# Performance work log

Hardware: AMD Instinct MI355X
Metric: run time of the kernel (lower is better)

## Reference

```python
import math
import jax, jax.numpy as jnp
from jax import lax

D_MODEL = 2048
BATCH = 4
SEQ = 2048
DEPTH = 1
DEC_BATCH = 128
DEC_SEQ = 8

ML_HEADS = 4
ML_DK = 256
ML_DV = 512
ML_QK = ML_HEADS * ML_DK
ML_V = ML_HEADS * ML_DV
HG_HEADS = 8
HG_DK = 128
HG_DV = 256
HG_K = HG_HEADS * HG_DK
HG_V = HG_HEADS * HG_DV
D_FF = 4 * D_MODEL
CHUNK = 64
LN_EPS = 1e-5
DEEPNORM_ALPHA = (2.0 * DEPTH) ** 0.25
DEEPNORM_BETA = (8.0 * DEPTH) ** -0.25
SPLITS = (ML_QK, ML_QK, ML_V, ML_HEADS, ML_HEADS, ML_V, HG_K, HG_K, HG_V, HG_V, D_MODEL, D_MODEL)
D_IN = sum(SPLITS)


def _layernorm(x, g, b):
    xf = x.astype(jnp.float32)
    mu = jnp.mean(xf, axis=-1, keepdims=True)
    var = jnp.mean(jnp.square(xf - mu), axis=-1, keepdims=True)
    return ((xf - mu) * lax.rsqrt(var + LN_EPS) * g.astype(jnp.float32) + b.astype(jnp.float32)).astype(x.dtype)


def _split_chunks(a, nc, L):
    a = a.reshape(a.shape[:2] + (nc, L) + a.shape[3:])
    return jnp.moveaxis(a, 2, 0)


def _merge_chunks(h):
    h = jnp.moveaxis(h, 0, 2)
    return h.reshape(h.shape[:2] + (h.shape[2] * h.shape[3],) + h.shape[4:])


def _mlstm(q, k, v, ig, lf, C0, n0, m0):
    T = q.shape[2]
    L = math.gcd(T, CHUNK)
    nc = T // L
    causal = jnp.tril(jnp.ones((L, L), dtype=bool))

    def step(carry, xs):
        C, n, m = carry
        qc, kc, vc, igc, lfc = xs
        b = jnp.cumsum(lfc, axis=-1)
        logd = b[..., :, None] - b[..., None, :] + igc[..., None, :]
        logd = jnp.where(causal, logd, -jnp.inf)
        inter = b + m[..., None]
        m_t = jnp.maximum(inter, jnp.max(logd, axis=-1))
        d = jnp.exp(logd - m_t[..., None])
        w_inter = jnp.exp(inter - m_t)
        s = jnp.einsum('bhtk,bhsk->bhts', qc, kc) * d
        num = jnp.einsum('bhts,bhsv->bhtv', s, vc) + w_inter[..., None] * jnp.einsum('bhtk,bhkv->bhtv', qc, C)
        den = jnp.sum(s, axis=-1) + w_inter * jnp.einsum('bhtk,bhk->bht', qc, n)
        h = num / jnp.maximum(jnp.abs(den), jnp.exp(-m_t))[..., None]
        m_new = m_t[..., -1]
        w_end = jnp.exp(b[..., -1:] - b + igc - m_new[..., None])
        decay = jnp.exp(b[..., -1] + m - m_new)
        C_new = decay[..., None, None] * C + jnp.einsum('bhs,bhsk,bhsv->bhkv', w_end, kc, vc)
        n_new = decay[..., None] * n + jnp.einsum('bhs,bhsk->bhk', w_end, kc)
        return (C_new, n_new, m_new), h

    xs = (_split_chunks(q, nc, L), _split_chunks(k, nc, L), _split_chunks(v, nc, L),
          _split_chunks(ig, nc, L), _split_chunks(lf, nc, L))
    (C, n, m), h = lax.scan(step, (C0, n0, m0), xs)
    return _merge_chunks(h), C, n, m


def _hgrn2(q, lf, kin, i, S0):
    T = q.shape[2]
    L = math.gcd(T, CHUNK)
    nc = T // L
    causal = jnp.tril(jnp.ones((L, L), dtype=bool))

    def step(S, xs):
        qc, lfc, kc, ic = xs
        G = jnp.cumsum(lfc, axis=2)
        rel = G[:, :, :, None, :] - G[:, :, None, :, :]
        rel = jnp.where(causal[:, :, None], rel, -jnp.inf)
        a = jnp.sum(qc[:, :, :, None, :] * jnp.exp(rel) * kc[:, :, None, :, :], axis=-1)
        o = jnp.einsum('bhts,bhsv->bhtv', a, ic) + jnp.einsum('bhtk,bhkv->bhtv', qc * jnp.exp(G), S)
        G_end = G[:, :, -1]
        S_new = jnp.exp(G_end)[..., None] * S + jnp.einsum('bhsk,bhsv->bhkv', kc * jnp.exp(G_end[:, :, None] - G), ic)
        return S_new, o

    xs = (_split_chunks(q, nc, L), _split_chunks(lf, nc, L), _split_chunks(kin, nc, L), _split_chunks(i, nc, L))
    S, o = lax.scan(step, S0, xs)
    return _merge_chunks(o), S


def _heads(a, n_heads):
    B, T, _ = a.shape
    return a.reshape(B, T, n_heads, -1).transpose(0, 2, 1, 3).astype(jnp.float32)


def _unheads(h):
    B, H, T, D = h.shape
    return h.transpose(0, 2, 1, 3).reshape(B, T, H * D)


def _layer(x, C0, n0, m0, S0, lb, w_in, b_ig, b_fg, ml_norm_g, hg_norm_g,
           w_branch_a, w_branch_b, w_out, ln1_g, ln1_b, w_up, w_down, ln2_g, ln2_b):
    f32 = jnp.float32
    offs = []
    acc = 0
    for s in SPLITS[:-1]:
        acc += s
        offs.append(acc)
    proj = jnp.einsum('btd,de->bte', x, w_in)
    (ml_q, ml_k, ml_v, ml_i, ml_f, ml_o, hg_q, hg_f, hg_i, hg_g, gate_a, gate_b) = jnp.split(proj, offs, axis=-1)

    q = _heads(ml_q, ML_HEADS)
    k = _heads(ml_k, ML_HEADS) * (ML_DK ** -0.5)
    v = _heads(ml_v, ML_HEADS)
    ig = (ml_i.astype(f32) + b_ig.astype(f32)).transpose(0, 2, 1)
    lf = jax.nn.log_sigmoid(ml_f.astype(f32) + b_fg.astype(f32)).transpose(0, 2, 1)
    h, C, n, m = _mlstm(q, k, v, ig, lf, C0.astype(f32), n0.astype(f32), m0.astype(f32))
    mu = jnp.mean(h, axis=-1, keepdims=True)
    var = jnp.mean(jnp.square(h - mu), axis=-1, keepdims=True)
    h = _unheads((h - mu) * lax.rsqrt(var + LN_EPS)) * ml_norm_g.astype(f32)
    branch_a = (h * jax.nn.sigmoid(ml_o.astype(f32))).astype(x.dtype)

    hq = _heads(hg_q, HG_HEADS)
    lbh = lb.reshape(HG_HEADS, 1, HG_DK)
    f = lbh + (1.0 - lbh) * jax.nn.sigmoid(_heads(hg_f, HG_HEADS))
    o, S = _hgrn2(hq, jnp.log(f), 1.0 - f, _heads(hg_i, HG_HEADS), S0.astype(f32))
    o = o * lax.rsqrt(jnp.mean(jnp.square(o), axis=-1, keepdims=True) + LN_EPS)
    o = _unheads(o) * hg_norm_g.astype(f32)
    branch_b = (o * jax.nn.silu(hg_g.astype(f32))).astype(x.dtype)

    ya = jnp.einsum('btv,vd->btd', branch_a, w_branch_a)
    yb = jnp.einsum('btv,vd->btd', branch_b, w_branch_b)
    merged = jax.nn.sigmoid(gate_a) * ya + jax.nn.sigmoid(gate_b) * yb
    mix = jnp.einsum('btd,de->bte', merged, w_out)
    x1 = _layernorm(DEEPNORM_ALPHA * x + mix, ln1_g, ln1_b)

    hid = jnp.square(jax.nn.relu(jnp.einsum('btd,df->btf', x1, w_up)))
    ff = jnp.einsum('btf,fd->btd', hid, w_down)
    y = _layernorm(DEEPNORM_ALPHA * x1 + ff, ln2_g, ln2_b)
    dt = x.dtype
    return y, C.astype(dt), n.astype(dt), m.astype(dt), S.astype(dt)


def setup_inputs(seed: int = 0) -> dict:
    key = jax.random.key(seed)
    ks = jax.random.split(key, 24)
    f32 = jnp.float32

    def nrm(k, shape, s):
        return jax.random.normal(k, shape, f32) * s

    return {
        "x_prompt": nrm(ks[0], (BATCH, SEQ, D_MODEL), 1.0),
        "x_sample": nrm(ks[1], (DEC_BATCH, DEC_SEQ, D_MODEL), 1.0),
        "state_mlstm_C": nrm(ks[2], (DEPTH, DEC_BATCH, ML_HEADS, ML_DK, ML_DV), 1.0),
        "state_mlstm_n": nrm(ks[3], (DEPTH, DEC_BATCH, ML_HEADS, ML_DK), 1.0),
        "state_mlstm_m": jax.random.uniform(ks[4], (DEPTH, DEC_BATCH, ML_HEADS), f32, 0.0, 3.0),
        "state_hgrn_S": nrm(ks[5], (DEPTH, DEC_BATCH, HG_HEADS, HG_DK, HG_DV), 1.0),
        "hg_lb_logits": nrm(ks[6], (DEPTH + 1, HG_K), 0.1),
        "w_in": nrm(ks[7], (DEPTH, D_MODEL, D_IN), D_MODEL ** -0.5),
        "b_ig": nrm(ks[8], (DEPTH, ML_HEADS), 0.1),
        "b_fg": jnp.linspace(3.0, 6.0, ML_HEADS, dtype=f32)[None, :] + nrm(ks[9], (DEPTH, ML_HEADS), 0.1),
        "ml_norm_g": 1.0 + nrm(ks[10], (DEPTH, ML_V), 0.05),
        "hg_norm_g": 1.0 + nrm(ks[11], (DEPTH, HG_V), 0.05),
        "w_branch_a": nrm(ks[12], (DEPTH, ML_V, D_MODEL), ML_V ** -0.5),
        "w_branch_b": nrm(ks[13], (DEPTH, HG_V, D_MODEL), HG_V ** -0.5),
        "w_out": nrm(ks[14], (DEPTH, D_MODEL, D_MODEL), DEEPNORM_BETA * D_MODEL ** -0.5),
        "ln1_g": 1.0 + nrm(ks[15], (DEPTH, D_MODEL), 0.05),
        "ln1_b": nrm(ks[16], (DEPTH, D_MODEL), 0.02),
        "w_up": nrm(ks[17], (DEPTH, D_MODEL, D_FF), D_MODEL ** -0.5),
        "w_down": nrm(ks[18], (DEPTH, D_FF, D_MODEL), DEEPNORM_BETA * D_FF ** -0.5),
        "ln2_g": 1.0 + nrm(ks[19], (DEPTH, D_MODEL), 0.05),
        "ln2_b": nrm(ks[20], (DEPTH, D_MODEL), 0.02),
    }


def reference(x_prompt, x_sample, state_mlstm_C, state_mlstm_n, state_mlstm_m, state_hgrn_S,
              hg_lb_logits, w_in, b_ig, b_fg, ml_norm_g, hg_norm_g, w_branch_a, w_branch_b, w_out,
              ln1_g, ln1_b, w_up, w_down, ln2_g, ln2_b):
    dt = x_prompt.dtype
    lb_all = jnp.cumsum(jax.nn.softmax(hg_lb_logits.astype(jnp.float32), axis=0), axis=0)
    xp, xs = x_prompt, x_sample
    Cp_l, np_l, mp_l, Sp_l = [], [], [], []
    Cs_l, ns_l, ms_l, Ss_l = [], [], [], []
    for l in range(DEPTH):
        params = (lb_all[l], w_in[l], b_ig[l], b_fg[l], ml_norm_g[l], hg_norm_g[l],
                  w_branch_a[l], w_branch_b[l], w_out[l], ln1_g[l], ln1_b[l], w_up[l], w_down[l], ln2_g[l], ln2_b[l])
        C0 = jnp.zeros((BATCH, ML_HEADS, ML_DK, ML_DV), dt)
        n0 = jnp.zeros((BATCH, ML_HEADS, ML_DK), dt)
        m0 = jnp.zeros((BATCH, ML_HEADS), dt)
        S0 = jnp.zeros((BATCH, HG_HEADS, HG_DK, HG_DV), dt)
        xp, Cp, n_p, mp, Sp = _layer(xp, C0, n0, m0, S0, *params)
        xs, Cs, n_s, ms, Ss = _layer(xs, state_mlstm_C[l], state_mlstm_n[l], state_mlstm_m[l], state_hgrn_S[l], *params)
        Cp_l.append(Cp); np_l.append(n_p); mp_l.append(mp); Sp_l.append(Sp)
        Cs_l.append(Cs); ns_l.append(n_s); ms_l.append(ms); Ss_l.append(Ss)
    return (xp, xs,
            jnp.stack(Cp_l), jnp.stack(np_l), jnp.stack(mp_l), jnp.stack(Sp_l),
            jnp.stack(Cs_l), jnp.stack(ns_l), jnp.stack(ms_l), jnp.stack(Ss_l))
```

## Files before the change

### kernel.hip

```cpp
#include <hip/hip_runtime.h>
#include <hip/hip_cooperative_groups.h>
#include <cstdio>
#include <cstdint>
namespace cg = cooperative_groups;

#define LAS __attribute__((address_space(3)))
typedef unsigned short bf16_t;
typedef short bf16x8 __attribute__((ext_vector_type(8)));
typedef short bf16x4 __attribute__((ext_vector_type(4)));
typedef float f32x4 __attribute__((ext_vector_type(4)));
typedef float f32x2 __attribute__((ext_vector_type(2)));
typedef unsigned u32x4 __attribute__((ext_vector_type(4)));
typedef unsigned u32x2 __attribute__((ext_vector_type(2)));

constexpr int D = 2048, NTP = 8192, NTS = 1024, NT = 9216, DIN = 16392, NP = 16384, DFF = 8192;
constexpr int C_MLQ = 0, C_MLK = 1024, C_MLV = 2048, C_MLO = 4096, C_HGQ = 6144, C_HGF = 7168, C_HGI = 8192, C_HGG = 10240, C_GA = 12288, C_GB = 14336;
constexpr float LN_EPS = 1e-5f;
constexpr float ALPHA = 1.189207115002721f;
constexpr size_t O_Y = 0, O_CP = 18874368, O_NP = 20971520, O_MP = 20975616, O_SP = 20975632, O_CS = 22024208, O_NS = 89133072, O_MS = 89264144, O_SS = 89264656;
constexpr size_t WS_CTL = 0;
constexpr size_t WS_BAR = 4096;
constexpr size_t WS_WIN = 32768;
constexpr size_t WS_WA = WS_WIN + (size_t)NP * D * 2;
constexpr size_t WS_WB = WS_WA + (size_t)D * D * 2;
// ... 121 lines not shown
    }
    __host__ __device__ bool next(int i, Unit& u) const {
        const long L = (long)i * G + c; if (L >= nwg) return false;
        map((int)L, u); return true;
    }
    __device__ __forceinline__ void a_ready(const Unit&) const {}
    __device__ __forceinline__ void done(const Unit&) const {}
};
struct TailOrder : StaticOrder {
    int nsub, ksub;
    __host__ __device__ void init(int K, int G_, int c_) { StaticOrder::init(8192, 2048, K, G_, c_); nsub = 256; ksub = K / 8; }
    __host__ __device__ bool next(int i, Unit& u) const {
        const long L = (long)i * G + c;
        if (L < nwg) { map((int)L, u); return true; }
        const int j = (int)(L - nwg); if (j >= nsub) return false;
        const int uu = j >> 3, ks = j & 7;
        u.pm = 32 + (uu & 3); u.pn = uu >> 2; u.k0 = ks * ksub; u.nt = ksub / BK; u.mode = 1 + ks; return true;
    }
};
struct EpiProj {
    static constexpr bool PERM = true, AFTER_DRAIN = false;
    bf16_t* O; int ldc;
    __device__ __forceinline__ void operator()(const f32x4 (&acc)[2][2][4][2], const Unit& u, int wr, int wc, int fr, int fq) const {
        const int row0 = u.pm * BM + wr * 64 + fr, col0 = u.pn * BM + wc * 32 + 8 * fq;
#pragma unroll
        for (int ai = 0; ai < 2; ++ai)
#pragma unroll
            for (int m = 0; m < 4; ++m) { bf16_t* rowp = O + (size_t)(row0 + ai * HALF + m * 16) * ldc + col0;
#pragma unroll
                for (int bj = 0; bj < 2; ++bj) { const f32x4 v0 = acc[ai][bj][m][0], v1 = acc[ai][bj][m][1];
                    u32x4 o; o.x = pk2(v0[0], v0[1]); o.y = pk2(v0[2], v0[3]); o.z = pk2(v1[0], v1[1]); o.w = pk2(v1[2], v1[3]);
                    *(u32x4*)(rowp + bj * HALF) = o; } }
    }
};
struct EpiHid {
    static constexpr bool PERM = true, AFTER_DRAIN = false;
    bf16_t* O; int ldc;
    __device__ __forceinline__ void operator()(const f32x4 (&acc)[2][2][4][2], const Unit& u, int wr, int wc, int fr, int fq) const {
        const int row0 = u.pm * BM + wr * 64 + fr, col0 = u.pn * BM + wc * 32 + 8 * fq;
#pragma unroll
        for (int ai = 0; ai < 2; ++ai)
#pragma unroll
            for (int m = 0; m < 4; ++m) { bf16_t* rowp = O + (size_t)(row0 + ai * HALF + m * 16) * ldc + col0;
#pragma unroll
                for (int bj = 0; bj < 2; ++bj) { f32x4 v0 = acc[ai][bj][m][0], v1 = acc[ai][bj][m][1];
#pragma unroll
                    for (int e = 0; e < 4; ++e) { const float a = fmaxf(v0[e], 0.f), b = fmaxf(v1[e], 0.f); v0[e] = a * a; v1[e] = b * b; }
                    u32x4 o; o.x = pk2(v0[0], v0[1]); o.y = pk2(v0[2], v0[3]); o.z = pk2(v1[0], v1[1]); o.w = pk2(v1[2], v1[3]);
                    *(u32x4*)(rowp + bj * HALF) = o; } }
    }
};
template <int PASS> struct EpiMerge {
    static constexpr bool PERM = true, AFTER_DRAIN = false;
    const bf16_t* proj; float* tmp; bf16_t* O; float* tmpT;
    __device__ __forceinline__ void operator()(const f32x4 (&acc)[2][2][4][2], const Unit& u, int wr, int wc, int fr, int fq) const {
        const int row0 = u.pm * BM + wr * 64 + fr, col0 = u.pn * BM + wc * 32 + 8 * fq;
        const bool part = u.mode != 0;
#pragma unroll
        for (int ai = 0; ai < 2; ++ai)
#pragma unroll
            for (int m = 0; m < 4; ++m) { const size_t row = (size_t)(row0 + ai * HALF + m * 16);
#pragma unroll
                for (int bj = 0; bj < 2; ++bj) { const int col = col0 + bj * HALF;
                    const u32x4 gv = *(const u32x4*)(proj + row * NP + (PASS == 0 ? C_GA : C_GB) + col);
                    f32x4 s0, s1;
                    s0[0] = sigmoidf_(bflo(gv.x)); s0[1] = sigmoidf_(bfhi(gv.x)); s0[2] = sigmoidf_(bflo(gv.y)); s0[3] = sigmoidf_(bfhi(gv.y));
                    s1[0] = sigmoidf_(bflo(gv.z)); s1[1] = sigmoidf_(bfhi(gv.z)); s1[2] = sigmoidf_(bflo(gv.w)); s1[3] = sigmoidf_(bfhi(gv.w));
                    f32x4 v0 = acc[ai][bj][m][0] * s0, v1 = acc[ai][bj][m][1] * s1;
                    if (part) { float* tp = tmpT + ((size_t)(u.mode - 1 + 8 * PASS) * NTS + (row - NTP)) * D + col; *(f32x4*)tp = v0; *(f32x4*)(tp + 4) = v1; }
                    else { float* tp = tmp + row * D + col;
                        if (PASS == 0) { *(f32x4*)tp = v0; *(f32x4*)(tp + 4) = v1; }
                        else { v0 += *(const f32x4*)tp; v1 += *(const f32x4*)(tp + 4);
                            u32x4 o; o.x = pk2(v0[0], v0[1]); o.y = pk2(v0[2], v0[3]); o.z = pk2(v1[0], v1[1]); o.w = pk2(v1[2], v1[3]);
                            *(u32x4*)(O + row * D + col) = o; } }
                    __builtin_amdgcn_sched_barrier(0); } }
    }
};
struct EpiRes {
    static constexpr bool PERM = false, AFTER_DRAIN = false;
    const float* rA; const float* rB; int split; float* Z; float* PT;
    __device__ __forceinline__ void operator()(const f32x4 (&acc)[2][2][4][2], const Unit& u, int wr, int wc, int fr, int fq) const {
        const int row0 = u.pm * BM + wr * 64 + fr, col0 = u.pn * BM + wc * 32 + 4 * fq;
        const bool part = u.mode != 0;
#pragma unroll
        for (int ai = 0; ai < 2; ++ai)
#pragma unroll
            for (int m = 0; m < 4; ++m) { const int row = row0 + ai * HALF + m * 16;
                const float* rp = (row < split ? rA + (size_t)row * D : rB + (size_t)(row - split) * D) + col0;
                float* zp = Z + (size_t)row * D + col0;
#pragma unroll
                for (int bj = 0; bj < 2; ++bj)
#pragma unroll
                    for (int n = 0; n < 2; ++n) {
                        if (part) *(f32x4*)(PT + ((size_t)(u.mode - 1) * NTS + (row - NTP)) * D + col0 + bj * HALF + n * 16) = acc[ai][bj][m][n];
                        else { const f32x4 r = *(const f32x4*)(rp + bj * HALF + n * 16);
                            *(f32x4*)(zp + bj * HALF + n * 16) = r * ALPHA + acc[ai][bj][m][n]; } } }
    }
};

template <class Epi, class Sched>
__device__ __forceinline__ void gemm_phase(PG8_LAS unsigned char* lds, const Gemm g, const Sched& S, const Epi& E) {
    const int tid = threadIdx.x, wid = __builtin_amdgcn_readfirstlane(tid >> 6), lane = tid & 63, wr = wid >> 2, wc = wid & 3, fr = lane & 15, fq = lane >> 4;
    const int K = g.K;
    unsigned voffA[2], voffB[2];
#pragma unroll
    for (int i = 0; i < 2; ++i) { int R, C; stage_rc(tid * 16 + i * 8192, R, C); const int Rb = Epi::PERM ? ((R & ~31) + perm32(R & 31)) : R;
        voffA[i] = (unsigned)(R * K + C) * 2u; voffB[i] = (unsigned)(Rb * K + C) * 2u; }
    const size_t kstep = (size_t)(BK * 2);
    const size_t hstep = (size_t)HALF * K * 2;
    const size_t tstep = 2 * hstep;
    const unsigned ldsw = (unsigned)wid * 1024u;
    const int aoff = lds_byte(wr * 64 + fr, fq * 8), boff = lds_byte(wc * 32 + fr, fq * 8);
#define PG8_SA(b, h) (((b) * 2 + (h)) * HTB)
#define PG8_SB(b, h) ((4 + (b) * 2 + (h)) * HTB)
#define PG8_STAGE(bufoff, gbase, voff) do { _Pragma("unroll") for (int _i = 0; _i < 2; ++_i) \
        __builtin_amdgcn_global_load_lds((const unsigned*)((const char*)(gbase) + (voff)[_i]), (PG8_LAS unsigned*)(lds + (bufoff) + ldsw + _i * 8192), 16, 0, 0); } while (0)
#define PG8_LDA(dst, b, h) do { _Pragma("unroll") for (int m = 0; m < 4; ++m) _Pragma("unroll") for (int k = 0; k < 2; ++k) dst[m][k] = *(const PG8_LAS bf16x8*)(lds + PG8_SA(b, h) + aoff + m * 2048 + k * 1024); } while (0)
#define PG8_LDB(dst, b, h) do { _Pragma("unroll") for (int n = 0; n < 2; ++n) _Pragma("unroll") for (int k = 0; k < 2; ++k) dst[n][k] = *(const PG8_LAS bf16x8*)(lds + PG8_SB(b, h) + boff + n * 2048 + k * 1024); } while (0)
#define PG8_MMA(ai, bj, At, Bt) do { __builtin_amdgcn_s_setprio(1); _Pragma("unroll") for (int m = 0; m < 4; ++m) _Pragma("unroll") for (int n = 0; n < 2; ++n) _Pragma("unroll") for (int k = 0; k < 2; ++k) \
        acc[ai][bj][m][n] = __builtin_amdgcn_mfma_f32_16x16x32_bf16(Bt[n][k], At[m][k], acc[ai][bj][m][n], 0, 0, 0); __builtin_amdgcn_s_setprio(0); } while (0)
#define PG8_WAIT_V(n) asm volatile("s_waitcnt vmcnt(" #n ")" ::: "memory")
#define PG8_WAIT_L(n) asm volatile("s_waitcnt lgkmcnt(" #n ")" ::: "memory")
#define PG8_BAR __builtin_amdgcn_s_barrier()
#define PG8_SCHED __builtin_amdgcn_sched_barrier(0)
    Unit cur, nxt; int ui = 0;
    if (!S.next(0, cur)) return;
    f32x4 acc[2][2][4][2];
#pragma unroll
    for (int a = 0; a < 2; ++a)
#pragma unroll
        for (int b = 0; b < 2; ++b)
#pragma unroll
            for (int m = 0; m < 4; ++m)
#pragma unroll
                for (int n = 0; n < 2; ++n) acc[a][b][m][n] = (f32x4){0.f, 0.f, 0.f, 0.f};
    bf16x8 At[4][2], B0[2][2], B1[2][2];
    const char* cA = (const char*)g.A + (size_t)cur.pm * tstep + (size_t)cur.k0 * 2; const char* cB = (const char*)g.Bt + (size_t)cur.pn * tstep + (size_t)cur.k0 * 2;
    S.a_ready(cur);
    PG8_STAGE(PG8_SB(0, 0), cB, voffB); PG8_STAGE(PG8_SA(0, 0), cA, voffA); PG8_STAGE(PG8_SB(0, 1), cB + hstep, voffB); PG8_STAGE(PG8_SA(0, 1), cA + hstep, voffA);
    if (wr == 1) PG8_BAR;
    PG8_WAIT_V(4); PG8_BAR;
    PG8_STAGE(PG8_SB(1, 0), cB + kstep, voffB); PG8_STAGE(PG8_SA(1, 0), cA + kstep, voffA); PG8_STAGE(PG8_SB(1, 1), cB + hstep + kstep, voffB);
    PG8_WAIT_V(6); PG8_BAR;
    for (;;) {
        const bool has_next = S.next(ui + 1, nxt);
        const char* nA = has_next ? (const char*)g.A + (size_t)nxt.pm * tstep + (size_t)nxt.k0 * 2 : cA; const char* nB = has_next ? (const char*)g.Bt + (size_t)nxt.pn * tstep + (size_t)nxt.k0 * 2 : cB;
        const int nt = cur.nt;
        for (int t = 0; t < nt; t += 2) {
            const bool last = (t == nt - 2);
// ... 34 lines not shown
    if (wr == 0) PG8_BAR;
    PG8_BAR;
    if constexpr (Epi::AFTER_DRAIN) { E.fused(acc, cur, wr, wc, fr, fq, lds, wid, lane); S.done(cur); }
#undef PG8_SA
#undef PG8_SB
#undef PG8_STAGE
#undef PG8_LDA
#undef PG8_LDB
#undef PG8_MMA
#undef PG8_WAIT_V
#undef PG8_WAIT_L
#undef PG8_BAR
#undef PG8_SCHED
}
}

__device__ __forceinline__ void transpose_item(const float* __restrict__ W, int src_ld, int src_col, bf16_t* __restrict__ WT, int K, int dst_row, int k0, LAS float* scr, int lane) {
    const int kr = lane >> 4, n4 = (lane & 15) * 4;
    f32x4 v[16];
#pragma unroll
    for (int i = 0; i < 16; ++i) v[i] = __builtin_nontemporal_load((const f32x4*)(W + (size_t)(k0 + i * 4 + kr) * src_ld + src_col + n4));
#pragma unroll
    for (int i = 0; i < 16; ++i) { LAS float* s = scr + (i * 4 + kr) * 65 + n4; s[0] = v[i][0]; s[1] = v[i][1]; s[2] = v[i][2]; s[3] = v[i][3]; }
    LDS_WAIT();
    const int c = lane & 7, nn = lane >> 3;
#pragma unroll
    for (int j = 0; j < 8; ++j) { const int n = nn + 8 * j; const LAS float* s = scr + (8 * c) * 65 + n;
        u32x4 o; o.x = pk2(s[0 * 65], s[1 * 65]); o.y = pk2(s[2 * 65], s[3 * 65]); o.z = pk2(s[4 * 65], s[5 * 65]); o.w = pk2(s[6 * 65], s[7 * 65]);
        *(u32x4*)(WT + (size_t)(dst_row + n) * K + k0 + 8 * c) = o; }
    LDS_WAIT();
}
__device__ __forceinline__ float log_sigmoid_(float x) { return fminf(x, 0.f) - log1pf(expf(-fabsf(x))); }

__device__ __forceinline__ void phase_prep(const Params& p, LAS unsigned char* lds) {
    const int tid = threadIdx.x, lane = tid & 63, wave = tid >> 6;
    LAS float* wg = (LAS float*)lds;
    LAS float* scr = (LAS float*)(lds + wave * 16640);
    bf16_t* WIN = (bf16_t*)(p.ws + WS_WIN); bf16_t* WA = (bf16_t*)(p.ws + WS_WA); bf16_t* WB = (bf16_t*)(p.ws + WS_WB);
    bf16_t* WOUT = (bf16_t*)(p.ws + WS_WOUT); bf16_t* WUP = (bf16_t*)(p.ws + WS_WUP); bf16_t* WDN = (bf16_t*)(p.ws + WS_WDN);
    const int gw = blockIdx.x * 8 + wave, NGW = gridDim.x * 8;
    constexpr int I_IN = 32 * 256, I_SQ = 32 * 32, I_UP = 32 * 128, I_DN = 128 * 32, NITEMS = I_IN + 3 * I_SQ + I_UP + I_DN;
    for (int it = gw; it < NITEMS; it += NGW) {
        int r = it;
        if (r < I_IN) { const int kb = r >> 8, nb = r & 255, n0 = nb * 64; transpose_item(p.w_in, DIN, n0 + (n0 >= 4096 ? 8 : 0), WIN, D, n0, kb * 64, scr, lane); continue; } r -= I_IN;
        if (r < I_SQ) { const int kb = r >> 5, nb = r & 31; transpose_item(p.w_a, D, nb * 64, WA, D, nb * 64, kb * 64, scr, lane); continue; } r -= I_SQ;
        if (r < I_SQ) { const int kb = r >> 5, nb = r & 31; transpose_item(p.w_b, D, nb * 64, WB, D, nb * 64, kb * 64, scr, lane); continue; } r -= I_SQ;
        if (r < I_SQ) { const int kb = r >> 5, nb = r & 31; transpose_item(p.w_out, D, nb * 64, WOUT, D, nb * 64, kb * 64, scr, lane); continue; } r -= I_SQ;
        if (r < I_UP) { const int kb = r >> 7, nb = r & 127; transpose_item(p.w_up, DFF, nb * 64, WUP, D, nb * 64, kb * 64, scr, lane); continue; } r -= I_UP;
        { const int kb = r >> 5, nb = r & 31; transpose_item(p.w_dn, D, nb * 64, WDN, DFF, nb * 64, kb * 64, scr, lane); }
    }
    __syncthreads();
    for (int d = tid; d < D; d += 512) {
        const f32x4 a = *(const f32x4*)(p.w_in + (size_t)d * DIN + 4096), b = *(const f32x4*)(p.w_in + (size_t)d * DIN + 4100);
        *(LAS f32x4*)(wg + d * 8) = a; *(LAS f32x4*)(wg + d * 8 + 4) = b;
    }
    __syncthreads();
    bf16_t* XB = (bf16_t*)(p.ws + WS_XB); float* GATES = (float*)(p.ws + WS_GATES);
    for (int row = gw; row < NT; row += NGW) {
        const float* xr = row < NTP ? p.xp + (size_t)row * D : p.xs + (size_t)(row - NTP) * D;
        float gs[8];
#pragma unroll
        for (int e = 0; e < 8; ++e) gs[e] = 0.f;
#pragma unroll
        for (int j = 0; j < 8; ++j) {
            const f32x4 v = ((const f32x4*)xr)[lane + 64 * j];
            u32x2 o; o.x = pk2(v[0], v[1]); o.y = pk2(v[2], v[3]);
            ((u32x2*)(XB + (size_t)row * D))[lane + 64 * j] = o;
#pragma unroll
            for (int e = 0; e < 4; ++e) { const int d = 4 * (lane + 64 * j) + e;
                const f32x4 w0 = *(const LAS f32x4*)(wg + d * 8), w1 = *(const LAS f32x4*)(wg + d * 8 + 4);
#pragma unroll
                for (int q = 0; q < 4; ++q) { gs[q] += v[e] * w0[q]; gs[4 + q] += v[e] * w1[q]; } }
        }
#pragma unroll
        for (int e = 0; e < 8; ++e) gs[e] = wave_sum(gs[e]);
        if (lane < 4) { float gi = lane == 0 ? gs[0] : lane == 1 ? gs[1] : lane == 2 ? gs[2] : gs[3];
            float gf = lane == 0 ? gs[4] : lane == 1 ? gs[5] : lane == 2 ? gs[6] : gs[7];
            GATES[(size_t)row * 8 + lane] = gi + p.b_ig[lane];
            GATES[(size_t)row * 8 + 4 + lane] = log_sigmoid_(gf + p.b_fg[lane]); }
    }
}

template <bool IS_ML>
__device__ __forceinline__ void chain_item(const Params& p, LAS unsigned char* lds, int bh, int sl) {
    constexpr int DK = IS_ML ? 256 : 128, NPC = DK / 64, NRB = DK / 16;
    constexpr int QS = (DK + 8) * 2, TS = 144, VRS = 272;
    constexpr int OFF_Q = 0, OFF_K = OFF_Q + 64 * QS, OFF_KT = OFF_K + 64 * QS, OFF_VT = OFF_KT + DK * TS, OFF_VR = OFF_VT + 128 * TS, OFF_P = OFF_VR + 64 * VRS, OFF_SM = OFF_P + 64 * TS;
    static_assert(OFF_SM + 10240 + 16 <= LDS_BYTES, "chain LDS");
    const int tid = threadIdx.x, lane = tid & 63, w = tid >> 6, g = lane >> 4, c16 = lane & 15;
    const int b = IS_ML ? (bh >> 2) : (bh >> 3), h = IS_ML ? (bh & 3) : (bh & 7);
    const bool isden = IS_ML && sl == 4;
    const int qcol = IS_ML ? C_MLQ + h * 256 : C_HGQ + h * 128, kcol = IS_ML ? C_MLK + h * 256 : C_HGF + h * 128;
    const int vcol = IS_ML ? C_MLV + h * 512 + (isden ? 0 : sl) * 128 : C_HGI + h * 256 + sl * 128;
    const bf16_t* proj = (const bf16_t*)(p.ws + WS_PROJ);
    const float* GATES = (const float*)(p.ws + WS_GATES);
    const size_t tok0 = (size_t)b * 2048;
    LAS unsigned char* Q = lds + OFF_Q; LAS unsigned char* Kr = lds + OFF_K; LAS unsigned char* KT = lds + OFF_KT;
    LAS unsigned char* VT = lds + OFF_VT; LAS unsigned char* VR = lds + OFF_VR; LAS unsigned char* P = lds + OFF_P;
    LAS float* SM = (LAS float*)(lds + OFF_SM);
    LAS float* SMW = SM + w * 320;
    const int prow = tid >> 3, pseg = tid & 7;
    u32x4 pq[NPC], pk[NPC], pv[2]; float pig = 0.f, plf = 0.f;
    auto prefetch = [&](int c) {
        const bf16_t* rp = proj + (tok0 + c * 64 + prow) * NP;
#pragma unroll
        for (int i = 0; i < NPC; ++i) { pq[i] = *(const u32x4*)(rp + qcol + i * 64 + pseg * 8); pk[i] = *(const u32x4*)(rp + kcol + i * 64 + pseg * 8); }
        if (!isden) {
#pragma unroll
            for (int i = 0; i < 2; ++i) pv[i] = *(const u32x4*)(rp + vcol + i * 64 + pseg * 8); }
        if (IS_ML) { pig = GATES[(tok0 + c * 64 + lane) * 8 + h]; plf = GATES[(tok0 + c * 64 + lane) * 8 + 4 + h]; }
    };
    prefetch(0);
    f32x4 S[NRB];
#pragma unroll
    for (int i = 0; i < NRB; ++i) S[i] = (f32x4){0.f, 0.f, 0.f, 0.f};
    float m_prev = 0.f;
    float lbk = 0.f;
    if (!IS_ML) { const int k = tid & 127; lbk = sigmoidf_(p.lbl[h * 128 + k] - p.lbl[1024 + h * 128 + k]); }
    float* OUT = (float*)(p.ws + (IS_ML ? WS_HA : WS_OB));
    const int ocol = IS_ML ? h * 512 + sl * 128 + w * 16 + c16 : h * 256 + sl * 128 + w * 16 + c16;

    for (int c = 0; c < 32; ++c) {
#pragma unroll
        for (int i = 0; i < NPC; ++i) { *(LAS u32x4*)(Q + prow * QS + (i * 64 + pseg * 8) * 2) = pq[i]; *(LAS u32x4*)(Kr + prow * QS + (i * 64 + pseg * 8) * 2) = pk[i]; }
        if (!isden) {
// ... 316 lines not shown
__device__ __forceinline__ void phase_rec(const Params& p, LAS unsigned char* lds, int cbase) {
    unsigned* ctr = (unsigned*)(p.ws + WS_CTL) + cbase;
    LAS int* slot = (LAS int*)(lds + LDS_BYTES - 16);
    if (RECMASK & 1) for (;;) { const int it = queue_next(ctr + 0, slot); if (it >= N_ML_CHAIN) break; chain_item<true>(p, lds, it / 5, it % 5); }
    if (RECMASK & 2) for (;;) { const int it = queue_next(ctr + 1, slot); if (it >= N_HG_CHAIN) break; chain_item<false>(p, lds, it >> 1, it & 1); }
    if (RECMASK & 4) for (;;) { const int it = queue_next(ctr + 2, slot); if (it >= N_ML_STREAM) break; stream_item<true>(p, lds, it); }
    if (RECMASK & 8) for (;;) { const int it = queue_next(ctr + 3, slot); if (it >= N_HG_STREAM) break; stream_item<false>(p, lds, it); }
}

__device__ __forceinline__ void phase_branch(const Params& p) {
    const int lane = threadIdx.x & 63, gw = blockIdx.x * 8 + (threadIdx.x >> 6), NGW = gridDim.x * 8;
    const bf16_t* proj = (const bf16_t*)(p.ws + WS_PROJ);
    const float* HA = (const float*)(p.ws + WS_HA); const float* OB = (const float*)(p.ws + WS_OB);
    const float* DEN = (const float*)(p.ws + WS_DEN); const float* MT = (const float*)(p.ws + WS_MT);
    bf16_t* BRA = (bf16_t*)(p.ws + WS_BRA); bf16_t* BRB = (bf16_t*)(p.ws + WS_BRB);
    for (int row = gw; row < NT; row += NGW) {
#pragma unroll
        for (int h = 0; h < 4; ++h) {
            const float* hp = HA + (size_t)row * D + h * 512 + lane * 8;
            f32x4 v0 = *(const f32x4*)hp, v1 = *(const f32x4*)(hp + 4);
            const float den = DEN[(size_t)row * 4 + h], mtt = MT[(size_t)row * 4 + h];
            const float inv = 1.f / fmaxf(fabsf(den), expf(-mtt));
            v0 *= inv; v1 *= inv;
            const float mu = wave_sum((v0[0] + v0[1]) + (v0[2] + v0[3]) + (v1[0] + v1[1]) + (v1[2] + v1[3])) * (1.f / 512.f);
            v0 -= mu; v1 -= mu;
            const float var = wave_sum((v0[0] * v0[0] + v0[1] * v0[1]) + (v0[2] * v0[2] + v0[3] * v0[3]) + (v1[0] * v1[0] + v1[1] * v1[1]) + (v1[2] * v1[2] + v1[3] * v1[3])) * (1.f / 512.f);
            const float rstd = 1.f / sqrtf(var + LN_EPS);
            const f32x4 g0 = *(const f32x4*)(p.mlg + h * 512 + lane * 8), g1 = *(const f32x4*)(p.mlg + h * 512 + lane * 8 + 4);
            const u32x4 ov = *(const u32x4*)(proj + (size_t)row * NP + C_MLO + h * 512 + lane * 8);
            const float og[8] = {bflo(ov.x), bfhi(ov.x), bflo(ov.y), bfhi(ov.y), bflo(ov.z), bfhi(ov.z), bflo(ov.w), bfhi(ov.w)};
            float r[8];
#pragma unroll
            for (int e = 0; e < 4; ++e) { r[e] = v0[e] * rstd * g0[e] * sigmoidf_(og[e]); r[4 + e] = v1[e] * rstd * g1[e] * sigmoidf_(og[4 + e]); }
            u32x4 o; o.x = pk2(r[0], r[1]); o.y = pk2(r[2], r[3]); o.z = pk2(r[4], r[5]); o.w = pk2(r[6], r[7]);
            *(u32x4*)(BRA + (size_t)row * D + h * 512 + lane * 8) = o;
        }
#pragma unroll
        for (int h = 0; h < 8; ++h) {
            const f32x4 v = *(const f32x4*)(OB + (size_t)row * D + h * 256 + lane * 4);
            const float ms = wave_sum((v[0] * v[0] + v[1] * v[1]) + (v[2] * v[2] + v[3] * v[3])) * (1.f / 256.f);
            const float rstd = 1.f / sqrtf(ms + LN_EPS);
            const f32x4 g = *(const f32x4*)(p.hgg + h * 256 + lane * 4);
            const u32x2 gv = *(const u32x2*)(proj + (size_t)row * NP + C_HGG + h * 256 + lane * 4);
            const float gg[4] = {bflo(gv.x), bfhi(gv.x), bflo(gv.y), bfhi(gv.y)};
            float r[4];
#pragma unroll
            for (int e = 0; e < 4; ++e) r[e] = v[e] * rstd * g[e] * gg[e] * sigmoidf_(gg[e]);
            u32x2 o; o.x = pk2(r[0], r[1]); o.y = pk2(r[2], r[3]);
            *(u32x2*)(BRB + (size_t)row * D + h * 256 + lane * 4) = o;
        }
    }
}

template <bool WRITE_BF>
__device__ __forceinline__ void phase_ln(const float* Z, const float* RT, const float* PT, const float* gam, const float* bet, float* OF, bf16_t* OBF) {
    const int lane = threadIdx.x & 63, gw = blockIdx.x * 8 + (threadIdx.x >> 6), NGW = gridDim.x * 8;
    for (int row = gw; row < NT; row += NGW) {
        f32x4 v[8]; float s = 0.f;
        if (row < NTP) { const f32x4* zr = (const f32x4*)(Z + (size_t)row * D);
#pragma unroll
            for (int j = 0; j < 8; ++j) v[j] = zr[lane + 64 * j]; }
        else { const f32x4* rr = (const f32x4*)(RT + (size_t)(row - NTP) * D);
#pragma unroll
            for (int j = 0; j < 8; ++j) v[j] = rr[lane + 64 * j] * ALPHA;
#pragma unroll
            for (int sidx = 0; sidx < 8; ++sidx) { const f32x4* pr = (const f32x4*)(PT + ((size_t)sidx * NTS + (row - NTP)) * D);
#pragma unroll
                for (int j = 0; j < 8; ++j) v[j] += pr[lane + 64 * j]; } }
#pragma unroll
        for (int j = 0; j < 8; ++j) s += (v[j][0] + v[j][1]) + (v[j][2] + v[j][3]);
        const float mu = wave_sum(s) * (1.f / D); float s2 = 0.f;
#pragma unroll
        for (int j = 0; j < 8; ++j) { v[j] -= mu; s2 += (v[j][0] * v[j][0] + v[j][1] * v[j][1]) + (v[j][2] * v[j][2] + v[j][3] * v[j][3]); }
        const float rstd = 1.f / sqrtf(wave_sum(s2) * (1.f / D) + LN_EPS);
#pragma unroll
        for (int j = 0; j < 8; ++j) { const f32x4 g = ((const f32x4*)gam)[lane + 64 * j], bb = ((const f32x4*)bet)[lane + 64 * j];
            const f32x4 o = v[j] * rstd * g + bb;
            ((f32x4*)(OF + (size_t)row * D))[lane + 64 * j] = o;
            if (WRITE_BF) { u32x2 ob; ob.x = pk2(o[0], o[1]); ob.y = pk2(o[2], o[3]); ((u32x2*)(OBF + (size_t)row * D))[lane + 64 * j] = ob; } }
    }
}

constexpr int N_PHASES = 10;
#ifndef PHMASK
#define PHMASK 1023
#endif
#ifndef PROBE_DUP
#define PROBE_DUP -1
#endif
#define PH_BEGIN(k) if ((k) > p.ph_lo && (k) < p.ph_hi) xcd_barrier(xb); if ((PHMASK & (1 << (k))) && (k) >= p.ph_lo && (k) < p.ph_hi)
__global__ void __launch_bounds__(512, 2) mega(Params p) {
    extern __shared__ __attribute__((aligned(16))) unsigned char shm[];
    LAS unsigned char* lds = (LAS unsigned char*)shm;
    cg::grid_group grid = cg::this_grid();
    if (p.ph_lo < 0) grid.sync();
    volatile LAS unsigned* xst = (volatile LAS unsigned*)(lds + LDS_BYTES - 32);
    if (threadIdx.x == 0) { xst[0] = 0u; xst[1] = 0u; }
    __syncthreads();
    const XcdBarrier xb = xcd_barrier_post((unsigned*)(p.ws + WS_BAR), xst);
    PH_BEGIN(0) phase_prep(p, lds);
    PH_BEGIN(1) { pg8::StaticOrder S; S.init(NT, NP, D, gridDim.x, blockIdx.x); pg8::Gemm g{(const bf16_t*)(p.ws + WS_XB), (const bf16_t*)(p.ws + WS_WIN), NT, NP, D};
        pg8::EpiProj E{(bf16_t*)(p.ws + WS_PROJ), NP}; pg8::gemm_phase(lds, g, S, E); }
    PH_BEGIN(2) phase_rec(p, lds, 0);
    PH_BEGIN(3) phase_branch(p);
    PH_BEGIN(4) {
        pg8::TailOrder S; S.init(D, gridDim.x, blockIdx.x);
        { pg8::Gemm g{(const bf16_t*)(p.ws + WS_BRA), (const bf16_t*)(p.ws + WS_WA), NT, D, D};
            pg8::EpiMerge<0> E{(const bf16_t*)(p.ws + WS_PROJ), (float*)(p.ws + WS_TMP), (bf16_t*)(p.ws + WS_MRG), (float*)(p.ws + WS_PART)}; pg8::gemm_phase(lds, g, S, E); }
        __syncthreads();
        { pg8::Gemm g{(const bf16_t*)(p.ws + WS_BRB), (const bf16_t*)(p.ws + WS_WB), NT, D, D};
            pg8::EpiMerge<1> E{(const bf16_t*)(p.ws + WS_PROJ), (float*)(p.ws + WS_TMP), (bf16_t*)(p.ws + WS_MRG), (float*)(p.ws + WS_PART)}; pg8::gemm_phase(lds, g, S, E); }
        xcd_barrier(xb);
        { const f32x4* tz = (const f32x4*)(p.ws + WS_PART); u32x2* mo = (u32x2*)((bf16_t*)(p.ws + WS_MRG) + (size_t)NTP * D);
            for (int i = blockIdx.x * 512 + threadIdx.x; i < NTS * D / 4; i += gridDim.x * 512) { f32x4 v = tz[i];
#pragma unroll
                for (int sidx = 1; sidx < 16; ++sidx) v += tz[(size_t)sidx * (NTS * D / 4) + i];
                u32x2 o; o.x = pk2(v[0], v[1]); o.y = pk2(v[2], v[3]); mo[i] = o; } }
    }
    PH_BEGIN(5) { pg8::TailOrder S; S.init(D, gridDim.x, blockIdx.x); pg8::Gemm g{(const bf16_t*)(p.ws + WS_MRG), (const bf16_t*)(p.ws + WS_WOUT), NT, D, D};
        pg8::EpiRes E{p.xp, p.xs, NTP, (float*)(p.ws + WS_Z1), (float*)(p.ws + WS_PART)}; pg8::gemm_phase(lds, g, S, E); }
    PH_BEGIN(6) phase_ln<true>((const float*)(p.ws + WS_Z1), p.xs, (const float*)(p.ws + WS_PART), p.ln1g, p.ln1b, (float*)(p.ws + WS_X1F), (bf16_t*)(p.ws + WS_X1B));
    PH_BEGIN(7) { pg8::StaticOrder S; S.init(NT, DFF, D, gridDim.x, blockIdx.x); pg8::Gemm g{(const bf16_t*)(p.ws + WS_X1B), (const bf16_t*)(p.ws + WS_WUP), NT, DFF, D};
        pg8::EpiHid E{(bf16_t*)(p.ws + WS_HID), DFF}; pg8::gemm_phase(lds, g, S, E); }
    PH_BEGIN(8) { pg8::TailOrder S; S.init(DFF, gridDim.x, blockIdx.x); pg8::Gemm g{(const bf16_t*)(p.ws + WS_HID), (const bf16_t*)(p.ws + WS_WDN), NT, D, DFF};
        pg8::EpiRes E{(const float*)(p.ws + WS_X1F), (const float*)(p.ws + WS_X1F), NT, (float*)(p.ws + WS_Z2), (float*)(p.ws + WS_PART)}; pg8::gemm_phase(lds, g, S, E); }
    PH_BEGIN(9) phase_ln<false>((const float*)(p.ws + WS_Z2), (const float*)(p.ws + WS_X1F) + (size_t)NTP * D, (const float*)(p.ws + WS_PART), p.ln2g, p.ln2b, p.out + O_Y, nullptr);
}

#ifndef MK_MULTI
#define MK_MULTI 0
#endif
extern "C" void kernel_launch(void* const* d_in, const int* in_sizes, int n_in, void* d_out, int out_size, void* d_ws, size_t ws_size, hipStream_t stream) {
    static int grid = 0;
    if (grid == 0) {
        int dev = 0, cus = 0, per = 0;
        if (n_in != 21 || ws_size < WS_END) { fprintf(stderr, "kernel_launch: unexpected n_in %d / ws_size %zu (need %zu)\n", n_in, ws_size, (size_t)WS_END); grid = -1; return; }
        (void)hipGetDevice(&dev);
        (void)hipDeviceGetAttribute(&cus, hipDeviceAttributeMultiprocessorCount, dev);
        (void)hipFuncSetAttribute((const void*)mega, hipFuncAttributeMaxDynamicSharedMemorySize, LDS_BYTES);
        (void)hipOccupancyMaxActiveBlocksPerMultiprocessor(&per, (const void*)mega, 512, LDS_BYTES);
        if (per < 1) { fprintf(stderr, "kernel_launch: occupancy query says %d blocks per CU\n", per); per = 1; }
        grid = cus;
    }
    if (grid < 0) return;
    (void)hipMemsetAsync((char*)d_ws + WS_CTL, 0, 32768, stream);
    Params p{};
    const float** pp = (const float**)&p;
    for (int i = 0; i < 21; ++i) pp[i] = (const float*)d_in[i];
    p.out = (float*)d_out; p.ws = (unsigned char*)d_ws; p.rep = 2;
#if MK_MULTI
    for (int ph = 0; ph < N_PHASES; ++ph) { p.ph_lo = ph; p.ph_hi = ph + 1; hipLaunchKernelGGL(mega, dim3(grid), dim3(512), LDS_BYTES, stream, p); }
#else
    p.ph_lo = 0; p.ph_hi = N_PHASES;
    void* args[] = {&p};
    hipError_t e = hipLaunchCooperativeKernel((const void*)mega, dim3(grid), dim3(512), args, LDS_BYTES, stream);
    if (e != hipSuccess) fprintf(stderr, "kernel_launch: cooperative launch failed: %s (grid %d)\n", hipGetErrorString(e), grid);
#endif
}
```

Baseline: 1.998 ms.

## Store residual, split-K partials and pre-norm sums in bf16 instead of fp32

Switches the intermediate buffers for the pre-LayerNorm sums (Z1, Z2), the split-K partial tiles and the merge partials from fp32 to bf16. The merge partials are now accumulated in place across the two passes, so the reducer reads 8 slices instead of 16. The FFN residual now comes from the bf16 copy of x1 rather than an fp32 copy, which removes the fp32 x1 write in the first LayerNorm. It also reorganises the LDS gate-weight layout to one row per gate so the gate dot product is vectorised. This cuts global memory traffic in the memory-bound tail phases, at the cost of bf16 rounding on residuals and partial sums.

```diff
diff --git a/kernel.hip b/kernel.hip
--- a/kernel.hip
+++ b/kernel.hip
@@ -197,7 +197,7 @@
 };
 template <int PASS> struct EpiMerge {
     static constexpr bool PERM = true, AFTER_DRAIN = false;
-    const bf16_t* proj; float* tmp; bf16_t* O; float* tmpT;
+    const bf16_t* proj; float* tmp; bf16_t* O; bf16_t* tmpT;
     __device__ __forceinline__ void operator()(const f32x4 (&acc)[2][2][4][2], const Unit& u, int wr, int wc, int fr, int fq) const {
         const int row0 = u.pm * BM + wr * 64 + fr, col0 = u.pn * BM + wc * 32 + 8 * fq;
         const bool part = u.mode != 0;
@@ -212,7 +212,9 @@
                     s0[0] = sigmoidf_(bflo(gv.x)); s0[1] = sigmoidf_(bfhi(gv.x)); s0[2] = sigmoidf_(bflo(gv.y)); s0[3] = sigmoidf_(bfhi(gv.y));
                     s1[0] = sigmoidf_(bflo(gv.z)); s1[1] = sigmoidf_(bfhi(gv.z)); s1[2] = sigmoidf_(bflo(gv.w)); s1[3] = sigmoidf_(bfhi(gv.w));
                     f32x4 v0 = acc[ai][bj][m][0] * s0, v1 = acc[ai][bj][m][1] * s1;
-                    if (part) { float* tp = tmpT + ((size_t)(u.mode - 1 + 8 * PASS) * NTS + (row - NTP)) * D + col; *(f32x4*)tp = v0; *(f32x4*)(tp + 4) = v1; }
+                    if (part) { bf16_t* tp = tmpT + ((size_t)(u.mode - 1) * NTS + (row - NTP)) * D + col;
+                        if (PASS == 1) { const u32x4 pv = *(const u32x4*)tp; v0 += (f32x4){bflo(pv.x), bfhi(pv.x), bflo(pv.y), bfhi(pv.y)}; v1 += (f32x4){bflo(pv.z), bfhi(pv.z), bflo(pv.w), bfhi(pv.w)}; }
+                        u32x4 o; o.x = pk2(v0[0], v0[1]); o.y = pk2(v0[2], v0[3]); o.z = pk2(v1[0], v1[1]); o.w = pk2(v1[2], v1[3]); *(u32x4*)tp = o; }
                     else { float* tp = tmp + row * D + col;
                         if (PASS == 0) { *(f32x4*)tp = v0; *(f32x4*)(tp + 4) = v1; }
                         else { v0 += *(const f32x4*)tp; v1 += *(const f32x4*)(tp + 4);
@@ -221,9 +223,9 @@
                     __builtin_amdgcn_sched_barrier(0); } }
     }
 };
-struct EpiRes {
+template <bool RES_BF16> struct EpiRes {
     static constexpr bool PERM = false, AFTER_DRAIN = false;
-    const float* rA; const float* rB; int split; float* Z; float* PT;
+    const float* rA; const float* rB; const bf16_t* rH; int split; bf16_t* Z; bf16_t* PT;
     __device__ __forceinline__ void operator()(const f32x4 (&acc)[2][2][4][2], const Unit& u, int wr, int wc, int fr, int fq) const {
         const int row0 = u.pm * BM + wr * 64 + fr, col0 = u.pn * BM + wc * 32 + 4 * fq;
         const bool part = u.mode != 0;
@@ -232,14 +234,19 @@
 #pragma unroll
             for (int m = 0; m < 4; ++m) { const int row = row0 + ai * HALF + m * 16;
                 const float* rp = (row < split ? rA + (size_t)row * D : rB + (size_t)(row - split) * D) + col0;
-                float* zp = Z + (size_t)row * D + col0;
+                const bf16_t* hp = rH + (size_t)row * D + col0;
+                bf16_t* zp = Z + (size_t)row * D + col0;
 #pragma unroll
                 for (int bj = 0; bj < 2; ++bj)
 #pragma unroll
                     for (int n = 0; n < 2; ++n) {
-                        if (part) *(f32x4*)(PT + ((size_t)(u.mode - 1) * NTS + (row - NTP)) * D + col0 + bj * HALF + n * 16) = acc[ai][bj][m][n];
-                        else { const f32x4 r = *(const f32x4*)(rp + bj * HALF + n * 16);
-                            *(f32x4*)(zp + bj * HALF + n * 16) = r * ALPHA + acc[ai][bj][m][n]; } } }
+                        if (part) { const f32x4 a = acc[ai][bj][m][n]; u32x2 o; o.x = pk2(a[0], a[1]); o.y = pk2(a[2], a[3]); *(u32x2*)(PT + ((size_t)(u.mode - 1) * NTS + (row - NTP)) * D + col0 + bj * HALF + n * 16) = o; }
+                        else { f32x4 r;
+                            if (RES_BF16) { const u32x2 hv = *(const u32x2*)(hp + bj * HALF + n * 16); r = (f32x4){bflo(hv.x), bfhi(hv.x), bflo(hv.y), bfhi(hv.y)}; }
+                            else r = *(const f32x4*)(rp + bj * HALF + n * 16);
+                            const f32x4 z = r * ALPHA + acc[ai][bj][m][n];
+                            u32x2 o; o.x = pk2(z[0], z[1]); o.y = pk2(z[2], z[3]);
+                            *(u32x2*)(zp + bj * HALF + n * 16) = o; } } }
     }
 };
 
@@ -380,7 +387,8 @@
     __syncthreads();
     for (int d = tid; d < D; d += 512) {
         const f32x4 a = *(const f32x4*)(p.w_in + (size_t)d * DIN + 4096), b = *(const f32x4*)(p.w_in + (size_t)d * DIN + 4100);
-        *(LAS f32x4*)(wg + d * 8) = a; *(LAS f32x4*)(wg + d * 8 + 4) = b;
+#pragma unroll
+        for (int q = 0; q < 4; ++q) { wg[q * 2048 + d] = a[q]; wg[(4 + q) * 2048 + d] = b[q]; }
     }
     __syncthreads();
     bf16_t* XB = (bf16_t*)(p.ws + WS_XB); float* GATES = (float*)(p.ws + WS_GATES);
@@ -395,10 +403,8 @@
             u32x2 o; o.x = pk2(v[0], v[1]); o.y = pk2(v[2], v[3]);
             ((u32x2*)(XB + (size_t)row * D))[lane + 64 * j] = o;
 #pragma unroll
-            for (int e = 0; e < 4; ++e) { const int d = 4 * (lane + 64 * j) + e;
-                const f32x4 w0 = *(const LAS f32x4*)(wg + d * 8), w1 = *(const LAS f32x4*)(wg + d * 8 + 4);
-#pragma unroll
-                for (int q = 0; q < 4; ++q) { gs[q] += v[e] * w0[q]; gs[4 + q] += v[e] * w1[q]; } }
+            for (int q = 0; q < 8; ++q) { const f32x4 wv = *(const LAS f32x4*)(wg + q * 2048 + 4 * (lane + 64 * j));
+                gs[q] += (v[0] * wv[0] + v[1] * wv[1]) + (v[2] * wv[2] + v[3] * wv[3]); }
         }
 #pragma unroll
         for (int e = 0; e < 8; ++e) gs[e] = wave_sum(gs[e]);
@@ -821,21 +827,25 @@
     }
 }
 
-template <bool WRITE_BF>
-__device__ __forceinline__ void phase_ln(const float* Z, const float* RT, const float* PT, const float* gam, const float* bet, float* OF, bf16_t* OBF) {
+template <bool FIRST>
+__device__ __forceinline__ void phase_ln(const bf16_t* Z, const float* RTF, const bf16_t* RTH, const bf16_t* PT, const float* gam, const float* bet, float* OF, bf16_t* OBF) {
     const int lane = threadIdx.x & 63, gw = blockIdx.x * 8 + (threadIdx.x >> 6), NGW = gridDim.x * 8;
     for (int row = gw; row < NT; row += NGW) {
         f32x4 v[8]; float s = 0.f;
-        if (row < NTP) { const f32x4* zr = (const f32x4*)(Z + (size_t)row * D);
-#pragma unroll
-            for (int j = 0; j < 8; ++j) v[j] = zr[lane + 64 * j]; }
-        else { const f32x4* rr = (const f32x4*)(RT + (size_t)(row - NTP) * D);
-#pragma unroll
-            for (int j = 0; j < 8; ++j) v[j] = rr[lane + 64 * j] * ALPHA;
-#pragma unroll
-            for (int sidx = 0; sidx < 8; ++sidx) { const f32x4* pr = (const f32x4*)(PT + ((size_t)sidx * NTS + (row - NTP)) * D);
-#pragma unroll
-                for (int j = 0; j < 8; ++j) v[j] += pr[lane + 64 * j]; } }
+        if (row < NTP) { const u32x2* zr = (const u32x2*)(Z + (size_t)row * D);
+#pragma unroll
+            for (int j = 0; j < 8; ++j) { const u32x2 h = zr[lane + 64 * j]; v[j] = (f32x4){bflo(h.x), bfhi(h.x), bflo(h.y), bfhi(h.y)}; } }
+        else {
+            if (FIRST) { const f32x4* rr = (const f32x4*)(RTF + (size_t)(row - NTP) * D);
+#pragma unroll
+                for (int j = 0; j < 8; ++j) v[j] = rr[lane + 64 * j] * ALPHA; }
+            else { const u32x2* rr = (const u32x2*)(RTH + (size_t)row * D);
+#pragma unroll
+                for (int j = 0; j < 8; ++j) { const u32x2 h = rr[lane + 64 * j]; v[j] = (f32x4){bflo(h.x), bfhi(h.x), bflo(h.y), bfhi(h.y)} * ALPHA; } }
+#pragma unroll
+            for (int sidx = 0; sidx < 8; ++sidx) { const u32x2* pr = (const u32x2*)(PT + ((size_t)sidx * NTS + (row - NTP)) * D);
+#pragma unroll
+                for (int j = 0; j < 8; ++j) { const u32x2 h = pr[lane + 64 * j]; v[j] += (f32x4){bflo(h.x), bfhi(h.x), bflo(h.y), bfhi(h.y)}; } } }
 #pragma unroll
         for (int j = 0; j < 8; ++j) s += (v[j][0] + v[j][1]) + (v[j][2] + v[j][3]);
         const float mu = wave_sum(s) * (1.f / D); float s2 = 0.f;
@@ -845,8 +855,8 @@
 #pragma unroll
         for (int j = 0; j < 8; ++j) { const f32x4 g = ((const f32x4*)gam)[lane + 64 * j], bb = ((const f32x4*)bet)[lane + 64 * j];
             const f32x4 o = v[j] * rstd * g + bb;
-            ((f32x4*)(OF + (size_t)row * D))[lane + 64 * j] = o;
-            if (WRITE_BF) { u32x2 ob; ob.x = pk2(o[0], o[1]); ob.y = pk2(o[2], o[3]); ((u32x2*)(OBF + (size_t)row * D))[lane + 64 * j] = ob; } }
+            if (FIRST) { u32x2 ob; ob.x = pk2(o[0], o[1]); ob.y = pk2(o[2], o[3]); ((u32x2*)(OBF + (size_t)row * D))[lane + 64 * j] = ob; }
+            else ((f32x4*)(OF + (size_t)row * D))[lane + 64 * j] = o; }
     }
 }
 
@@ -875,25 +885,25 @@
     PH_BEGIN(4) {
         pg8::TailOrder S; S.init(D, gridDim.x, blockIdx.x);
         { pg8::Gemm g{(const bf16_t*)(p.ws + WS_BRA), (const bf16_t*)(p.ws + WS_WA), NT, D, D};
-            pg8::EpiMerge<0> E{(const bf16_t*)(p.ws + WS_PROJ), (float*)(p.ws + WS_TMP), (bf16_t*)(p.ws + WS_MRG), (float*)(p.ws + WS_PART)}; pg8::gemm_phase(lds, g, S, E); }
+            pg8::EpiMerge<0> E{(const bf16_t*)(p.ws + WS_PROJ), (float*)(p.ws + WS_TMP), (bf16_t*)(p.ws + WS_MRG), (bf16_t*)(p.ws + WS_PART)}; pg8::gemm_phase(lds, g, S, E); }
         __syncthreads();
         { pg8::Gemm g{(const bf16_t*)(p.ws + WS_BRB), (const bf16_t*)(p.ws + WS_WB), NT, D, D};
-            pg8::EpiMerge<1> E{(const bf16_t*)(p.ws + WS_PROJ), (float*)(p.ws + WS_TMP), (bf16_t*)(p.ws + WS_MRG), (float*)(p.ws + WS_PART)}; pg8::gemm_phase(lds, g, S, E); }
+            pg8::EpiMerge<1> E{(const bf16_t*)(p.ws + WS_PROJ), (float*)(p.ws + WS_TMP), (bf16_t*)(p.ws + WS_MRG), (bf16_t*)(p.ws + WS_PART)}; pg8::gemm_phase(lds, g, S, E); }
         xcd_barrier(xb);
-        { const f32x4* tz = (const f32x4*)(p.ws + WS_PART); u32x2* mo = (u32x2*)((bf16_t*)(p.ws + WS_MRG) + (size_t)NTP * D);
-            for (int i = blockIdx.x * 512 + threadIdx.x; i < NTS * D / 4; i += gridDim.x * 512) { f32x4 v = tz[i];
-#pragma unroll
-                for (int sidx = 1; sidx < 16; ++sidx) v += tz[(size_t)sidx * (NTS * D / 4) + i];
+        { const u32x2* tz = (const u32x2*)(p.ws + WS_PART); u32x2* mo = (u32x2*)((bf16_t*)(p.ws + WS_MRG) + (size_t)NTP * D);
+            for (int i = blockIdx.x * 512 + threadIdx.x; i < NTS * D / 4; i += gridDim.x * 512) { f32x4 v = (f32x4){0.f, 0.f, 0.f, 0.f};
+#pragma unroll
+                for (int sidx = 0; sidx < 8; ++sidx) { const u32x2 h = tz[(size_t)sidx * (NTS * D / 4) + i]; v += (f32x4){bflo(h.x), bfhi(h.x), bflo(h.y), bfhi(h.y)}; }
                 u32x2 o; o.x = pk2(v[0], v[1]); o.y = pk2(v[2], v[3]); mo[i] = o; } }
     }
     PH_BEGIN(5) { pg8::TailOrder S; S.init(D, gridDim.x, blockIdx.x); pg8::Gemm g{(const bf16_t*)(p.ws + WS_MRG), (const bf16_t*)(p.ws + WS_WOUT), NT, D, D};
-        pg8::EpiRes E{p.xp, p.xs, NTP, (float*)(p.ws + WS_Z1), (float*)(p.ws + WS_PART)}; pg8::gemm_phase(lds, g, S, E); }
-    PH_BEGIN(6) phase_ln<true>((const float*)(p.ws + WS_Z1), p.xs, (const float*)(p.ws + WS_PART), p.ln1g, p.ln1b, (float*)(p.ws + WS_X1F), (bf16_t*)(p.ws + WS_X1B));
+        pg8::EpiRes<false> E{p.xp, p.xs, nullptr, NTP, (bf16_t*)(p.ws + WS_Z1), (bf16_t*)(p.ws + WS_PART)}; pg8::gemm_phase(lds, g, S, E); }
+    PH_BEGIN(6) phase_ln<true>((const bf16_t*)(p.ws + WS_Z1), p.xs, nullptr, (const bf16_t*)(p.ws + WS_PART), p.ln1g, p.ln1b, nullptr, (bf16_t*)(p.ws + WS_X1B));
     PH_BEGIN(7) { pg8::StaticOrder S; S.init(NT, DFF, D, gridDim.x, blockIdx.x); pg8::Gemm g{(const bf16_t*)(p.ws + WS_X1B), (const bf16_t*)(p.ws + WS_WUP), NT, DFF, D};
         pg8::EpiHid E{(bf16_t*)(p.ws + WS_HID), DFF}; pg8::gemm_phase(lds, g, S, E); }
     PH_BEGIN(8) { pg8::TailOrder S; S.init(DFF, gridDim.x, blockIdx.x); pg8::Gemm g{(const bf16_t*)(p.ws + WS_HID), (const bf16_t*)(p.ws + WS_WDN), NT, D, DFF};
-        pg8::EpiRes E{(const float*)(p.ws + WS_X1F), (const float*)(p.ws + WS_X1F), NT, (float*)(p.ws + WS_Z2), (float*)(p.ws + WS_PART)}; pg8::gemm_phase(lds, g, S, E); }
-    PH_BEGIN(9) phase_ln<false>((const float*)(p.ws + WS_Z2), (const float*)(p.ws + WS_X1F) + (size_t)NTP * D, (const float*)(p.ws + WS_PART), p.ln2g, p.ln2b, p.out + O_Y, nullptr);
+        pg8::EpiRes<true> E{nullptr, nullptr, (const bf16_t*)(p.ws + WS_X1B), NT, (bf16_t*)(p.ws + WS_Z2), (bf16_t*)(p.ws + WS_PART)}; pg8::gemm_phase(lds, g, S, E); }
+    PH_BEGIN(9) phase_ln<false>((const bf16_t*)(p.ws + WS_Z2), nullptr, (const bf16_t*)(p.ws + WS_X1B), (const bf16_t*)(p.ws + WS_PART), p.ln2g, p.ln2b, p.out + O_Y, nullptr);
 }
 
 #ifndef MK_MULTI
```

New measurement: 1.925 ms. 1.04x faster.
